# Kernel tuning notes

Measured on AMD Instinct MI355X. Metric: run time of the kernel, lower is better.

The kernel has to match this reference:

```python
"""Hybrid bidirectional encoder trunk: 4 pre-norm residual layers plus a final RMSNorm.

Even layers: one combined input projection feeding two parallel head groups:
  A) LongNet-style dilated sliding-window attention (12 heads; every head runs the
     three (window, dilation) configs (128,1), (512,4), (2048,16) with keys gathered
     by stride, and the three branch outputs are merged by their softmax denominators),
  B) FNet-style Fourier mixing on 4 channel groups (real part of the 2-D DFT over
     positions x group channels, then a per-group linear map).
  Outputs are concatenated into one output projection.
Odd layers: differential attention (8 heads, two softmax maps whose difference weights
  the values, learned lambda, per-head RMSNorm).
Every layer: RMSNorm + squared-ReLU MLP.
T5 relative-position bias (32 buckets, one table shared by all layers; columns
partitioned among the 12 A heads and the 8 C heads) is added to all attention logits.

Inputs: x (BATCH, SEQ, D_MODEL) float32 plus parameters; output (BATCH, SEQ, D_MODEL).
"""
import math
import jax, jax.numpy as jnp
from jax import lax

D_MODEL = 2048
BATCH = 1
SEQ = 8192
DEPTH = 4

HEAD_DIM = 128
N_MIX_HEADS = D_MODEL // HEAD_DIM
A_HEADS = 3 * N_MIX_HEADS // 4
A_WIDTH = A_HEADS * HEAD_DIM
B_GROUPS = N_MIX_HEADS - A_HEADS
B_GROUP_DIM = HEAD_DIM
B_WIDTH = B_GROUPS * B_GROUP_DIM
EVEN_IN_WIDTH = 3 * A_WIDTH + B_WIDTH
DILATED_CONFIGS = ((128, 1), (512, 4), (2048, 16))
C_HEADS = D_MODEL // (2 * HEAD_DIM)
C_QK_WIDTH = C_HEADS * 2 * HEAD_DIM
C_V_DIM = 2 * HEAD_DIM
ODD_IN_WIDTH = 2 * C_QK_WIDTH + C_HEADS * C_V_DIM
D_FF = 4 * D_MODEL
NUM_BUCKETS = 32
MAX_DISTANCE = 1024
BIAS_HEADS = A_HEADS + C_HEADS
Q_BLOCK = 128
NORM_EPS = 1e-6
NEG_INF = -1e30
N_EVEN = (DEPTH + 1) // 2
N_ODD = DEPTH // 2


def rmsnorm(x, g):
    xf = x.astype(jnp.float32)
    y = xf * lax.rsqrt(jnp.mean(xf * xf, axis=-1, keepdims=True) + NORM_EPS)
    return (y * g.astype(jnp.float32)).astype(x.dtype)


def t5_bucket(rel):
    """Bidirectional T5 bucket of rel = key_pos - query_pos (int32)."""
    half = NUM_BUCKETS // 2
    base = jnp.where(rel > 0, half, 0)
    n = jnp.abs(rel)
    max_exact = half // 2
    nf = jnp.maximum(n, 1).astype(jnp.float32)
    large = max_exact + (jnp.log(nf / max_exact) / math.log(MAX_DISTANCE / max_exact)
                         * (half - max_exact)).astype(jnp.int32)
    large = jnp.minimum(large, half - 1)
    return base + jnp.where(n < max_exact, n, large)


def dilated_branch(q, k, v, table_a, window, dil):
    """Centred dilated window: offsets 0, +-dil, ..., +-window/2. q,k,v: (B,S,H,Dh).
    Returns output (B,S,H,Dh) float32 and log-sum-exp (B,S,H)."""
    B, S, H, Dh = q.shape
    half = window // (2 * dil)
    qb = half
    L = S // dil
    nb = -(-L // qb)
    Lp = nb * qb

    def to_cls(t):
        t = t.reshape(B, L, dil, H, Dh).transpose(0, 2, 1, 3, 4)
        return jnp.pad(t, ((0, 0), (0, 0), (0, Lp - L), (0, 0), (0, 0)))

    def band(t):
        tp = jnp.pad(t, ((0, 0), (0, 0), (qb, qb), (0, 0), (0, 0)))
        tp = tp.reshape(B, dil, nb + 2, qb, H, Dh)
        return jnp.concatenate([tp[:, :, :-2], tp[:, :, 1:-1], tp[:, :, 2:]], axis=3)

    qblk = to_cls(q).reshape(B, dil, nb, qb, H, Dh)
    kband = band(to_cls(k))
    vband = band(to_cls(v)).astype(jnp.float32)

    qi = jnp.arange(qb)
    kj = jnp.arange(3 * qb)
    rel = kj[None, :] - qb - qi[:, None]
    t_key = jnp.arange(nb)[:, None] * qb + kj[None, :] - qb
    key_ok = (t_key >= 0) & (t_key < L)
    mask = (jnp.abs(rel) <= half)[None] & key_ok[:, None, :]
    bias = table_a.astype(jnp.float32)[t5_bucket(rel * dil)].transpose(2, 0, 1)

    logits = jnp.einsum('bcnqhd,bcnkhd->bcnhqk', qblk, kband).astype(jnp.float32)
    logits = logits * (1.0 / math.sqrt(Dh)) + bias[None, None, None]
    logits = jnp.where(mask[None, None, :, None], logits, NEG_INF)
    m = jnp.max(logits, axis=-1, keepdims=True)
    p = jnp.exp(logits - m)
    den = jnp.sum(p, axis=-1)
    o = jnp.einsum('bcnhqk,bcnkhd->bcnqhd', p, vband)
    o = o / den.transpose(0, 1, 2, 4, 3)[..., None]
    lse = (m[..., 0] + jnp.log(den)).transpose(0, 1, 2, 4, 3)

    o = o.reshape(B, dil, Lp, H, Dh)[:, :, :L].transpose(0, 2, 1, 3, 4).reshape(B, S, H, Dh)
    lse = lse.reshape(B, dil, Lp, H)[:, :, :L].transpose(0, 2, 1, 3).reshape(B, S, H)
    return o, lse


def dilated_attention(q, k, v, table_a):
    outs, lses = [], []
    for window, dil in DILATED_CONFIGS:
        o, l = dilated_branch(q, k, v, table_a, window, dil)
        outs.append(o)
        lses.append(l)
    w = jax.nn.softmax(jnp.stack(lses, axis=0), axis=0)
    return jnp.sum(w[..., None] * jnp.stack(outs, axis=0), axis=0)


def fourier_mix(u, w_f):
    """u: (B,S,B_WIDTH) -> Re DFT2 over (positions, group channels), per-group linear map."""
    B, S, _ = u.shape
    g = u.reshape(B, S, B_GROUPS, B_GROUP_DIM).astype(jnp.float32)
    f = jnp.fft.fft2(g, axes=(1, 3), norm='ortho').real
    return jnp.einsum('bsgc,gce->bsge', f, w_f.astype(jnp.float32)).reshape(B, S, B_WIDTH)


def even_mixer(h, w_in, w_f, w_out, table):
    B, S, _ = h.shape
    proj = h @ w_in
    qa = proj[..., :A_WIDTH].reshape(B, S, A_HEADS, HEAD_DIM)
    ka = proj[..., A_WIDTH:2 * A_WIDTH].reshape(B, S, A_HEADS, HEAD_DIM)
    va = proj[..., 2 * A_WIDTH:3 * A_WIDTH].reshape(B, S, A_HEADS, HEAD_DIM)
    ub = proj[..., 3 * A_WIDTH:]
    oa = dilated_attention(qa, ka, va, table[:, :A_HEADS]).reshape(B, S, A_WIDTH)
    ob = fourier_mix(ub, w_f)
    return jnp.concatenate([oa, ob], axis=-1).astype(h.dtype) @ w_out


def diff_attention(h, w_qkv, w_out, lq1, lk1, lq2, lk2, subln_g, table, layer_idx):
    B, S, _ = h.shape
    lambda_init = 0.8 - 0.6 * math.exp(-0.3 * layer_idx)
    proj = h @ w_qkv
    q = proj[..., :C_QK_WIDTH].reshape(B, S, C_HEADS, 2, HEAD_DIM)
    k = proj[..., C_QK_WIDTH:2 * C_QK_WIDTH].reshape(B, S, C_HEADS, 2, HEAD_DIM)
    v = proj[..., 2 * C_QK_WIDTH:].reshape(B, S, C_HEADS, C_V_DIM).astype(jnp.float32)
    f32 = jnp.float32
    lam = (jnp.exp(jnp.sum(lq1.astype(f32) * lk1.astype(f32)))
           - jnp.exp(jnp.sum(lq2.astype(f32) * lk2.astype(f32))) + lambda_init)
    table_c = table[:, A_HEADS:].astype(f32)
    nqb = S // Q_BLOCK
    qblocks = jnp.moveaxis(q.reshape(B, nqb, Q_BLOCK, C_HEADS, 2, HEAD_DIM), 1, 0)
    kpos = jnp.arange(S)
    scale = 1.0 / math.sqrt(HEAD_DIM)

    def one_block(args):
        qb, i = args
        qpos = i * Q_BLOCK + jnp.arange(Q_BLOCK)
        rel = kpos[None, :] - qpos[:, None]
        bias = table_c[t5_bucket(rel)].transpose(2, 0, 1)
        logits = jnp.einsum('bqhcd,bkhcd->bhcqk', qb, k).astype(f32) * scale
        p = jax.nn.softmax(logits + bias[None, :, None], axis=-1)
        a = p[:, :, 0] - lam * p[:, :, 1]
        return jnp.einsum('bhqk,bkhe->bqhe', a, v)

    o = lax.map(one_block, (qblocks, jnp.arange(nqb)))
    o = jnp.moveaxis(o, 0, 1).reshape(B, S, C_HEADS, C_V_DIM)
    o = rmsnorm(o, subln_g) * (1.0 - lambda_init)
    return o.reshape(B, S, C_HEADS * C_V_DIM).astype(h.dtype) @ w_out


def sqrelu_mlp(h, w1, w2):
    return jnp.square(jax.nn.relu(h @ w1)) @ w2


def setup_inputs(seed: int = 0) -> dict:
    key = jax.random.key(seed)
    ks = jax.random.split(key, 20)
    f32 = jnp.float32
    nrm = lambda k, shape, s: jax.random.normal(k, shape, f32) * s
    return {
        'x': nrm(ks[0], (BATCH, SEQ, D_MODEL), 1.0),
        'norm_mix_g': 1.0 + nrm(ks[1], (DEPTH, D_MODEL), 0.02),
        'norm_ffn_g': 1.0 + nrm(ks[2], (DEPTH, D_MODEL), 0.02),
        'norm_final_g': 1.0 + nrm(ks[3], (D_MODEL,), 0.02),
        'rel_bias_table': nrm(ks[4], (NUM_BUCKETS, BIAS_HEADS), 0.3),
        'w_in_even': nrm(ks[5], (N_EVEN, D_MODEL, EVEN_IN_WIDTH), D_MODEL ** -0.5),
        'w_fnet': nrm(ks[6], (N_EVEN, B_GROUPS, B_GROUP_DIM, B_GROUP_DIM), B_GROUP_DIM ** -0.5),
        'w_out_even': nrm(ks[7], (N_EVEN, D_MODEL, D_MODEL), D_MODEL ** -0.5),
        'w_qkv_odd': nrm(ks[8], (N_ODD, D_MODEL, ODD_IN_WIDTH), D_MODEL ** -0.5),
        'lambda_q1': nrm(ks[9], (N_ODD, HEAD_DIM), 0.1),
        'lambda_k1': nrm(ks[10], (N_ODD, HEAD_DIM), 0.1),
        'lambda_q2': nrm(ks[11], (N_ODD, HEAD_DIM), 0.1),
        'lambda_k2': nrm(ks[12], (N_ODD, HEAD_DIM), 0.1),
        'subln_g': 1.0 + nrm(ks[13], (N_ODD, C_V_DIM), 0.02),
        'w_out_odd': nrm(ks[14], (N_ODD, D_MODEL, D_MODEL), D_MODEL ** -0.5),
        'w_ff1': nrm(ks[15], (DEPTH, D_MODEL, D_FF), D_MODEL ** -0.5),
        'w_ff2': nrm(ks[16], (DEPTH, D_FF, D_MODEL), 0.5 * D_FF ** -0.5),
    }


def reference(x, norm_mix_g, norm_ffn_g, norm_final_g, rel_bias_table, w_in_even, w_fnet,
              w_out_even, w_qkv_odd, lambda_q1, lambda_k1, lambda_q2, lambda_k2, subln_g,
              w_out_odd, w_ff1, w_ff2):
    for i in range(DEPTH):
        h = rmsnorm(x, norm_mix_g[i])
        j = i // 2
        if i % 2 == 0:
            x = x + even_mixer(h, w_in_even[j], w_fnet[j], w_out_even[j], rel_bias_table)
        else:
            x = x + diff_attention(h, w_qkv_odd[j], w_out_odd[j], lambda_q1[j], lambda_k1[j],
                                   lambda_q2[j], lambda_k2[j], subln_g[j], rel_bias_table, i)
        x = x + sqrelu_mlp(rmsnorm(x, norm_ffn_g[i]), w_ff1[i], w_ff2[i])
    return rmsnorm(x, norm_final_g)
```

## Files before the change

### kernel.hip

```cpp
#include <hip/hip_runtime.h>
#include <hip/hip_bf16.h>
#include <hip/hip_cooperative_groups.h>
#include <cstdio>
#include <cstdint>
namespace cg = cooperative_groups;

namespace pg8 {
#define PG8_LAS __attribute__((address_space(3)))
typedef unsigned short bf16_t;
typedef short bf16x8 __attribute__((ext_vector_type(8)));
typedef float f32x4 __attribute__((ext_vector_type(4)));
typedef unsigned u32x4 __attribute__((ext_vector_type(4)));
constexpr int BM = 256, BK = 64, HALF = 128, HTB = HALF * BK * 2  , STAGE_BYTES = 8 * HTB, NXCD = 8, WGM = 8;

__host__ __device__ __forceinline__ int lds_byte(int r, int c) { const int st = (r >> 4) * 2 + (c >> 5), rr = r & 15, cc = c & 31, ob = rr * 64 + cc * 2; return st * 1024 + (ob ^ (((ob >> 9) & 1) << 5)); }
__host__ __device__ __forceinline__ void stage_rc(int b, int& R, int& C) { const int st = b / 1024, sb = b % 1024, swz = sb ^ (((sb >> 9) & 1) << 5); R = (st >> 1) * 16 + swz / 64; C = (st & 1) * 32 + (swz % 64) / 2; }
__host__ __device__ __forceinline__ int perm32(int rho) { const int n = rho >> 4, i = rho & 15; return 8 * (i >> 2) + 4 * n + (i & 3); }

struct Unit { int pm, pn, kc; };
struct Gemm { const bf16_t* A; const bf16_t* Bt; int lda, ldb, K; int bsplit_pm = 1 << 30; int bsplit_off = 0; };

struct Order {
    int nM, nN, nK, nwg, tot, G, c;
    __device__ void init(int M, int N, int nK_, int G_, int c_) { nM = M / BM; nN = N / BM; nK = nK_; nwg = nM * nN; tot = nwg * nK; G = G_; c = c_; }
// ... 251 lines not shown
}
__device__ __forceinline__ int v_st(int k, int c) { const int kk = (k & ~0xC) | ((k & 4) << 1) | ((k & 8) >> 1); return ((kk >> 3) * 4 + (c >> 5)) * 512 + ((kk & 7) * 32 + (c & 31)) * 2; }
__device__ __forceinline__ int v_rd_base(int lane) { return ((lane & 3) << 3) | (((lane >> 2) & 3) << 6) | (((lane >> 4) & 1) << 5) | (((lane >> 5) & 1) << 8); }
constexpr int v_rd_off(int d0, int ks, int half) { return d0 * 512 + ks * 4096 + half * 2048; }
template <int OFF> __device__ __forceinline__ s16x4 tr_read(int vb) {
  s16x4 r; asm volatile("ds_read_b64_tr_b16 %0, %1 offset:%2" : "=&v"(r) : "v"(vb), "i"(OFF) : "memory"); return r;
}
template <int D0> __device__ __forceinline__ void pv_one(f32x16& od, int vb, bf16x8 pa0, bf16x8 pa1, bf16x8 pa2, bf16x8 pa3) {
  const s16x4 l0 = tr_read<v_rd_off(D0, 0, 0)>(vb), h0 = tr_read<v_rd_off(D0, 0, 1)>(vb), l1 = tr_read<v_rd_off(D0, 1, 0)>(vb), h1 = tr_read<v_rd_off(D0, 1, 1)>(vb);
  const s16x4 l2 = tr_read<v_rd_off(D0, 2, 0)>(vb), h2 = tr_read<v_rd_off(D0, 2, 1)>(vb), l3 = tr_read<v_rd_off(D0, 3, 0)>(vb), h3 = tr_read<v_rd_off(D0, 3, 1)>(vb);
  asm volatile("s_waitcnt lgkmcnt(0)" ::: "memory"); SBAR();
#define PK(L, H) (bf16x8){L[0], L[1], L[2], L[3], H[0], H[1], H[2], H[3]}
  od = __builtin_amdgcn_mfma_f32_32x32x16_bf16(pa0, PK(l0, h0), od, 0, 0, 0);
  od = __builtin_amdgcn_mfma_f32_32x32x16_bf16(pa1, PK(l1, h1), od, 0, 0, 0);
  od = __builtin_amdgcn_mfma_f32_32x32x16_bf16(pa2, PK(l2, h2), od, 0, 0, 0);
  od = __builtin_amdgcn_mfma_f32_32x32x16_bf16(pa3, PK(l3, h3), od, 0, 0, 0);
#undef PK
}
__device__ __forceinline__ void pv_d0(f32x16* o, int vb, bf16x8 pa0, bf16x8 pa1, bf16x8 pa2, bf16x8 pa3) {
  pv_one<0>(o[0], vb, pa0, pa1, pa2, pa3); pv_one<1>(o[1], vb, pa0, pa1, pa2, pa3); pv_one<2>(o[2], vb, pa0, pa1, pa2, pa3); pv_one<3>(o[3], vb, pa0, pa1, pa2, pa3);
}
template <int KS> __device__ __forceinline__ void pv_ks(f32x16* o, int vb, bf16x8 pa) {
  const s16x4 l0 = tr_read<v_rd_off(0, KS, 0)>(vb), h0 = tr_read<v_rd_off(0, KS, 1)>(vb), l1 = tr_read<v_rd_off(1, KS, 0)>(vb), h1 = tr_read<v_rd_off(1, KS, 1)>(vb);
  const s16x4 l2 = tr_read<v_rd_off(2, KS, 0)>(vb), h2 = tr_read<v_rd_off(2, KS, 1)>(vb), l3 = tr_read<v_rd_off(3, KS, 0)>(vb), h3 = tr_read<v_rd_off(3, KS, 1)>(vb);
  asm volatile("s_waitcnt lgkmcnt(0)" ::: "memory"); SBAR();
#define PK(L, H) (bf16x8){L[0], L[1], L[2], L[3], H[0], H[1], H[2], H[3]}
  o[0] = __builtin_amdgcn_mfma_f32_32x32x16_bf16(pa, PK(l0, h0), o[0], 0, 0, 0);
  o[1] = __builtin_amdgcn_mfma_f32_32x32x16_bf16(pa, PK(l1, h1), o[1], 0, 0, 0);
  o[2] = __builtin_amdgcn_mfma_f32_32x32x16_bf16(pa, PK(l2, h2), o[2], 0, 0, 0);
  o[3] = __builtin_amdgcn_mfma_f32_32x32x16_bf16(pa, PK(l3, h3), o[3], 0, 0, 0);
#undef PK
}

__device__ __forceinline__ int t5_bucket(int rel) {
  const int base = rel > 0 ? 16 : 0; const int n = rel < 0 ? -rel : rel;
  const int v = n < 8 ? n : (n < 15 ? 8 : (n < 27 ? 9 : (n < 50 ? 10 : (n < 91 ? 11 : (n < 166 ? 12 : (n < 305 ? 13 : (n < 559 ? 14 : 15)))))));
  return base + v;
}

template <int MODE>
__device__ __forceinline__ void attn_core(const bf16* __restrict__ Qw, const bf16* __restrict__ Kh, const bf16* __restrict__ Vh, const long ldk,
                                          const int kbeg, const int NT, const int L, const int qrow, const int qw0,
                                          const float* tab, const int taboff, const float cL, const float cR,
                                          char* lds, f32x16 (&o)[4], float& l_out, float& m_out) {
  using St = Stage<bf16>;
  int tid_ = threadIdx.x; asm volatile("" : "+v"(tid_));
  const int tid = tid_, wid = __builtin_amdgcn_readfirstlane(tid >> 6), lane = tid & 63, r32 = lane & 31, hi = lane >> 5;
  bf16* V_lds = (bf16*)lds; bf16* K_lds = (bf16*)(lds + 2 * SHM_V);
  float* ws = (float*)(lds + LDS_WS) + wid * 64; float* al_l = ws + 32;
  float m_reg = (MODE == 0) ? 0.f : -1e30f, l_reg = 0; bf16x8 qr[8];
#pragma unroll
  for (int d = 0; d < 4; ++d) o[d] = f32x16{};
#pragma unroll
  for (int d0 = 0; d0 < 8; ++d0) qr[d0] = St::ld8(Qw + d0 * 16);
  const int sr = tid >> 4, sc = (tid & 15) * 8, vst0 = v_st(sr, sc), vst1 = v_st(32 + sr, sc);
  const int vb0 = (int)(uintptr_t)V_lds + v_rd_base(lane);
  struct { typename St::T vs0, vs1, ks0, ks1; } sr_[2];
#define CLAMPR(x) ((x) < 0 ? 0 : ((x) > L - 1 ? L - 1 : (x)))
#define SLOAD(i, j) do { const int k0_ = kbeg + (j) * KVBLK; const long ra_ = (long)CLAMPR(k0_ + sr) * ldk + sc, rb_ = (long)CLAMPR(k0_ + 32 + sr) * ldk + sc; \
    sr_[i].vs0 = St::ld8(Vh + ra_); sr_[i].vs1 = St::ld8(Vh + rb_); sr_[i].ks0 = St::ld8(Kh + ra_); sr_[i].ks1 = St::ld8(Kh + rb_); } while (0)
#define SWRITE(b, i) do { *(bf16x8*)((char*)V_lds + (b) * SHM_V + vst0) = St::tobf(sr_[i].vs0);          \
    *(bf16x8*)((char*)V_lds + (b) * SHM_V + vst1) = St::tobf(sr_[i].vs1); int kc = sc * 2;               \
    *(bf16x8*)((char*)K_lds + (b) * SHM_K + KSWZ(sr, kc)) = St::tobf(sr_[i].ks0);                       \
    *(bf16x8*)((char*)K_lds + (b) * SHM_K + KSWZ(32 + sr, kc)) = St::tobf(sr_[i].ks1); } while (0)
#define SWAIT() asm volatile("s_waitcnt vmcnt(4)" ::: "memory")
#define RESC(a) do { if (__any((a) < 1.f)) { if (hi == 0) al_l[r32] = (a); asm volatile("s_waitcnt lgkmcnt(0)" ::: "memory"); \
    for (int d = 0; d < 4; ++d) for (int r = 0; r < 16; ++r) o[d][r] *= al_l[crow(r, hi)]; } } while (0)
#define FILLP(P0, P1, v) do { _Pragma("unroll") for (int r = 0; r < 16; ++r) { P0[r] = (v); P1[r] = (v); } } while (0)
#define LOOKP(P0, P1, k0_) do { const float* tp_ = tab + ((k0_) - qrow + taboff + 4 * hi); \
    _Pragma("unroll") for (int r = 0; r < 16; ++r) { P0[r] = tp_[(r & 3) + 8 * (r >> 2)]; P1[r] = tp_[32 + (r & 3) + 8 * (r >> 2)]; } } while (0)
#ifdef EXP_SIMPLEINIT
#define INIT0(P0, P1, k0_) FILLP(P0, P1, cL)
#else
#define INIT0(P0, P1, k0_) do { if (k0_ + 63 - qw0 <= -559 || k0_ - qw0 - 31 >= 559) { const float cc_ = ((k0_ < qw0) ? cL : cR) - m_reg; FILLP(P0, P1, cc_); } \
    else { LOOKP(P0, P1, k0_); _Pragma("unroll") for (int r = 0; r < 16; ++r) { P0[r] -= m_reg; P1[r] -= m_reg; } } } while (0)
#endif
#define PSM(P0, P1, mn_, al_, first_) do { if (MODE == 0) partialSM0(P0, P1, m_reg, al_, first_); else partialSM(P0, P1, m_reg, mn_, al_); } while (0)
#define INITP(P0, P1, j) do { const int k0_ = kbeg + (j) * KVBLK; \
    if (MODE == 0) { INIT0(P0, P1, k0_); } \
    else { if (k0_ < 0 || k0_ >= L || k0_ - qw0 - 31 > 64 || k0_ + 63 - qw0 < -64) { FILLP(P0, P1, NEGBIG); live_ = false; } else LOOKP(P0, P1, k0_); } } while (0)
  f32x16 pA0, pA1, pB0, pB1; float mnA, mnB, alA, alB; bf16x8 pa0, pa1, pa2, pa3;
  constexpr int SE = 0, SO = 1;
  SLOAD(SE, 0); asm volatile("s_waitcnt vmcnt(0)" ::: "memory"); SWRITE(0, SE); __syncthreads();
  bool live_ = true; INITP(pA0, pA1, 0); qkt(pA0, pA1, K_lds, qr, r32, hi); PSM(pA0, pA1, mnA, alA, true);
  SLOAD(SO, 1); if (2 < NT) SLOAD(SE, 2);
  SWAIT(); SWRITE(1, SO); __syncthreads();
  for (int j = 1; j + 1 < NT; j += 2) {
    SBAR(); live_ = true; INITP(pB0, pB1, j);
    SBAR(); qkt(pB0, pB1, (bf16*)((char*)K_lds + SHM_K), qr, r32, hi);
    finishSM(pA0, pA1, alA, l_reg, pa0, pa1, pa2, pa3); SBAR();
    SLOAD(SO, j + 2); SBAR();
    pv_d0(o, vb0, pa0, pa1, pa2, pa3); PSM(pB0, pB1, mnB, alB, false);
    __syncthreads(); SWAIT(); SWRITE(0, SE);
    RESC(alB); __syncthreads();
    SBAR(); live_ = true; INITP(pA0, pA1, j + 1);
    SBAR(); qkt(pA0, pA1, K_lds, qr, r32, hi);
    finishSM(pB0, pB1, alB, l_reg, pa0, pa1, pa2, pa3); SBAR();
    if (j + 3 < NT) SLOAD(SE, j + 3); SBAR();
    pv_d0(o, vb0 + (int)SHM_V, pa0, pa1, pa2, pa3); PSM(pA0, pA1, mnA, alA, false);
    __syncthreads(); SWAIT(); SWRITE(1, SO);
    RESC(alA); __syncthreads();
  }
  SBAR(); live_ = true; INITP(pB0, pB1, NT - 1);
  SBAR(); qkt(pB0, pB1, (bf16*)((char*)K_lds + SHM_K), qr, r32, hi);
  finishSM(pA0, pA1, alA, l_reg, pa0, pa1, pa2, pa3); SBAR();
  pv_d0(o, vb0, pa0, pa1, pa2, pa3); PSM(pB0, pB1, mnB, alB, false);
  __syncthreads(); RESC(alB);
  finishSM(pB0, pB1, alB, l_reg, pa0, pa1, pa2, pa3); SBAR();
  pv_d0(o, vb0 + (int)SHM_V, pa0, pa1, pa2, pa3);
  l_out = l_reg; m_out = m_reg;
#undef CLAMPR
#undef SLOAD
#undef SWRITE
#undef SWAIT
#undef RESC
#undef FILLP
#undef LOOKP
#undef INITP
#undef PSM
#undef INIT0
}
}
namespace att3 {
using namespace att;
constexpr int VBUF = 32768, KBUF = 16384;
constexpr int L_V = 0, L_K = 2 * VBUF, L_XM = L_K + 2 * KBUF, L_XP = L_XM + 2048, L_WS = L_XP + 32768, L_TAB = L_WS + 2048, L_END = L_TAB + 8192;
__device__ __forceinline__ void attn_core3(const bf16* __restrict__ Qw, const bf16* __restrict__ Kh, const bf16* __restrict__ Vh, const long ldk, const int NT,
                                           const int qrow, const int qw0, const float* tab, const float cL, const float cR, char* lds, f32x16 (&o)[4], float& l_out) {
  using St = Stage<bf16>;
  constexpr float THR2 = THR * 1.4426950408889634f;
  int tid_ = threadIdx.x; asm volatile("" : "+v"(tid_));
  const int tid = tid_, wid = __builtin_amdgcn_readfirstlane(tid >> 6), lane = tid & 63, r32 = lane & 31, hi = lane >> 5, vh = wid & 1;
  char* V_lds = lds + L_V; char* K_lds = lds + L_K;
  float* xm = (float*)(lds + L_XM); char* xp = lds + L_XP;
  float* al_l = (float*)(lds + L_WS) + wid * 64;
  float m_reg = 0.f, l_reg = 0.f, pm_own; bf16x8 qr[8];
#pragma unroll
  for (int d = 0; d < 4; ++d) o[d] = f32x16{};
#pragma unroll
  for (int d0 = 0; d0 < 8; ++d0) qr[d0] = St::ld8(Qw + d0 * 16);
  const int vb0 = (int)(uintptr_t)V_lds + vh * 16384 + v_rd_base(lane);
  typedef __attribute__((address_space(3))) unsigned lds_u32; typedef __attribute__((address_space(3))) char lds_c;
  lds_c* const kdst = (lds_c*)K_lds + wid * 1024; lds_c* const vdst = (lds_c*)V_lds + wid * 1024;
  const int r8_ = (lane >> 2) & 7;
  const unsigned lk_off = (unsigned)(((lane >> 4) * (int)ldk + (((lane & 15) ^ ((wid * 4 + (lane >> 4)) & 7)) * 8)) * 2);
  const unsigned lv_off = (unsigned)((((r8_ & 3) + 8 * (r8_ >> 2)) * (int)ldk + 32 * (lane >> 5) + 8 * (lane & 3)) * 2);
#define DMA_K(t, kbuf) do { _Pragma("unroll") for (int i = 0; i < 2; ++i) { const char* sb_ = (const char*)Kh + ((long)((t) * KVBLK + wid * 4 + 32 * i) * ldk) * 2; \
      __builtin_amdgcn_global_load_lds((const unsigned*)(sb_ + lk_off), (lds_u32*)(kdst + (kbuf) * KBUF + i * 8192), 16, 0, 0); } } while (0)
#define DMA_V(t, vbuf) do { _Pragma("unroll") for (int i = 0; i < 4; ++i) { const int S_ = (wid >> 1) + 4 * (i & 1); \
      const char* sb_ = (const char*)Vh + ((long)((t) * KVBLK + 16 * (S_ >> 1) + 4 * (S_ & 1)) * ldk + (i >> 1) * 128 + 64 * (wid & 1)) * 2; \
      __builtin_amdgcn_global_load_lds((const unsigned*)(sb_ + lv_off), (lds_u32*)(vdst + (vbuf) * VBUF + i * 8192), 16, 0, 0); } } while (0)
#define WAITBAR() asm volatile("s_waitcnt vmcnt(0) lgkmcnt(0)\n\ts_barrier" ::: "memory")
#define INIT3(P, t) do { const int k0_ = (t) * KVBLK + 32 * vh; \
    if (k0_ + 31 - qw0 <= -559 || k0_ - qw0 - 31 >= 559) { const float cc_ = ((k0_ < qw0) ? cL : cR) - m_reg; _Pragma("unroll") for (int r = 0; r < 16; ++r) P[r] = cc_; } \
    else { const float* tp_ = tab + (k0_ - qrow + 1024 + 4 * hi); _Pragma("unroll") for (int r = 0; r < 16; ++r) P[r] = tp_[(r & 3) + 8 * (r >> 2)] - m_reg; } } while (0)
#define ROWMAX3(P, xbuf) do { float pmx = P[0]; _Pragma("unroll") for (int r = 1; r < 16; ++r) pmx = fmaxf(pmx, P[r]); \
    auto rr = __builtin_amdgcn_permlane32_swap(__float_as_uint(pmx), __float_as_uint(pmx), false, false); pm_own = fmaxf(__uint_as_float(rr[0]), __uint_as_float(rr[1])); \
    if (hi == 0) xm[(xbuf) * 256 + wid * 32 + r32] = pm_own; } while (0)
#define PACK3(P, B, OUT) do { unsigned a0 = cvtpk(P[B + 0], P[B + 1]), a1 = cvtpk(P[B + 2], P[B + 3]), b0 = cvtpk(P[B + 4], P[B + 5]), b1 = cvtpk(P[B + 6], P[B + 7]); \
    auto r0 = __builtin_amdgcn_permlane32_swap(a0, b0, false, false); auto r1 = __builtin_amdgcn_permlane32_swap(a1, b1, false, false); \
    u32x4 w = {r0[0], r1[0], r0[1], r1[1]}; OUT = *reinterpret_cast<bf16x8*>(&w); } while (0)
#define STAGE3(j, PC, PN, EV, FIRST_, LAST_) do { \
    if (!(LAST_) && (j) + 2 < NT) DMA_K((j) + 2, (EV) ? 0 : 1); \
    DMA_V((j), (EV) ? 0 : 1); \
    bf16x8 qX, qY; if (!(FIRST_)) { qX = *(const bf16x8*)(xp + ((EV) ? 1 : 0) * 16384 + (wid ^ 1) * 2048 + lane * 32); qY = *(const bf16x8*)(xp + ((EV) ? 1 : 0) * 16384 + (wid ^ 1) * 2048 + lane * 32 + 16); } \
    const float pmx_ = fmaxf(pm_own, xm[((EV) ? 0 : 1) * 256 + (wid ^ 1) * 32 + r32]); float alpha = 1.f; \
    if (FIRST_) { m_reg = pmx_; _Pragma("unroll") for (int r = 0; r < 16; ++r) PC[r] -= pmx_; } \
    else if (!__builtin_expect(__all(pmx_ <= THR2), 1)) { const float dl = fmaxf(pmx_, 0.f); m_reg += dl; alpha = __builtin_amdgcn_exp2f(-dl); _Pragma("unroll") for (int r = 0; r < 16; ++r) PC[r] -= dl; } \
    if (!(LAST_)) { INIT3(PN, (j) + 1); \
      const char* kb_ = K_lds + ((EV) ? 1 : 0) * KBUF; \
      _Pragma("unroll") for (int d0 = 0; d0 < 8; ++d0) { const int cb = (d0 * 16 + hi * 8) * 2; \
        const bf16x8 bk = *reinterpret_cast<const bf16x8*>(kb_ + KSWZ(32 * vh + r32, cb)); PN = __builtin_amdgcn_mfma_f32_32x32x16_bf16(bk, qr[d0], PN, 0, 0, 0); \
        PC[2 * d0] = __builtin_amdgcn_exp2f(PC[2 * d0]); PC[2 * d0 + 1] = __builtin_amdgcn_exp2f(PC[2 * d0 + 1]); } } \
    else { _Pragma("unroll") for (int r = 0; r < 16; ++r) PC[r] = __builtin_amdgcn_exp2f(PC[r]); } \
    { bf16x8 a0_, a1_, a2_, a3_; const int vbb_ = vb0 + ((EV) ? 1 : 0) * VBUF; \
      if (!(FIRST_)) { a0_ = vh ? qX : paX; a1_ = vh ? qY : paY; a2_ = vh ? paX : qX; a3_ = vh ? paY : qY; pv_ks<0>(o, vbb_, a0_); } \
      if (!(LAST_)) ROWMAX3(PN, (EV) ? 1 : 0); \
      if (!(FIRST_)) pv_ks<1>(o, vbb_, a1_); \
      { float ps = 0.f; _Pragma("unroll") for (int r = 0; r < 16; ++r) ps += PC[r]; \
        auto rr = __builtin_amdgcn_permlane32_swap(__float_as_uint(ps), __float_as_uint(ps), false, false); ps = __uint_as_float(rr[0]) + __uint_as_float(rr[1]); l_reg = l_reg * alpha + ps; } \
      if (!(FIRST_)) pv_ks<2>(o, vbb_, a2_); \
      PACK3(PC, 0, paX); \
      if (!(FIRST_)) pv_ks<3>(o, vbb_, a3_); \
      PACK3(PC, 8, paY); \
      *(bf16x8*)(xp + ((EV) ? 0 : 1) * 16384 + wid * 2048 + lane * 32) = paX; *(bf16x8*)(xp + ((EV) ? 0 : 1) * 16384 + wid * 2048 + lane * 32 + 16) = paY; } \
    if (__any(alpha < 1.f)) { if (hi == 0) al_l[r32] = alpha; asm volatile("s_waitcnt lgkmcnt(0)" ::: "memory"); \
      _Pragma("unroll") for (int d = 0; d < 4; ++d) _Pragma("unroll") for (int r = 0; r < 16; ++r) o[d][r] *= al_l[crow(r, hi)]; } \
// ... 113 lines not shown
}

template <bool OUTF32>
__device__ __forceinline__ void rms_row(const float* xrow, const float* g, void* orow, int lane) {
    const f32x4* xr = (const f32x4*)xrow + lane; const f32x4* gr = (const f32x4*)g + lane;
    f32x4 v[8]; float s = 0.f;
#pragma unroll
    for (int j = 0; j < 8; ++j) { v[j] = xr[64 * j]; s += (v[j].x * v[j].x + v[j].y * v[j].y) + (v[j].z * v[j].z + v[j].w * v[j].w); }
    const float rstd = 1.f / sqrtf(wave_sum(s) * (1.f / DM) + NORM_EPS);
#pragma unroll
    for (int j = 0; j < 8; ++j) { const f32x4 gg = gr[64 * j]; const f32x4 y = v[j] * rstd * gg;
        if (OUTF32) ((f32x4*)orow)[lane + 64 * j] = y;
        else { v2u w; w.x = pk2(y.x, y.y); w.y = pk2(y.z, y.w); ((v2u*)orow)[lane + 64 * j] = w; } }
}
__device__ __forceinline__ void rms_pair_row(const float* x, const float* g, bf16r* Hh, bf16r* HPM, int t, int lane) {
    const f32x4* xa = (const f32x4*)(x + (size_t)t * DM) + lane; const f32x4* xb = (const f32x4*)(x + (size_t)(t + 4096) * DM) + lane; const f32x4* gr = (const f32x4*)g + lane;
    f32x4 a[8], b[8]; float sa = 0.f, sb = 0.f;
#pragma unroll
    for (int j = 0; j < 8; ++j) { a[j] = xa[64 * j]; b[j] = xb[64 * j]; sa += (a[j].x * a[j].x + a[j].y * a[j].y) + (a[j].z * a[j].z + a[j].w * a[j].w); sb += (b[j].x * b[j].x + b[j].y * b[j].y) + (b[j].z * b[j].z + b[j].w * b[j].w); }
    const float ra = 1.f / sqrtf(wave_sum(sa) * (1.f / DM) + NORM_EPS), rb = 1.f / sqrtf(wave_sum(sb) * (1.f / DM) + NORM_EPS);
#pragma unroll
    for (int j = 0; j < 8; ++j) { const f32x4 gg = gr[64 * j]; const f32x4 ya = a[j] * ra * gg, yb = b[j] * rb * gg, yp = ya + yb, ym = ya - yb; v2u w;
        w.x = pk2(ya.x, ya.y); w.y = pk2(ya.z, ya.w); ((v2u*)(Hh + (size_t)t * DM))[lane + 64 * j] = w;
        w.x = pk2(yb.x, yb.y); w.y = pk2(yb.z, yb.w); ((v2u*)(Hh + (size_t)(t + 4096) * DM))[lane + 64 * j] = w;
        w.x = pk2(yp.x, yp.y); w.y = pk2(yp.z, yp.w); ((v2u*)(HPM + (size_t)t * DM))[lane + 64 * j] = w;
        w.x = pk2(ym.x, ym.y); w.y = pk2(ym.z, ym.w); ((v2u*)(HPM + (size_t)(t + 4096) * DM))[lane + 64 * j] = w; }
}
__device__ __forceinline__ void rms_pair_phase(const float* x, const float* g, bf16r* Hh, bf16r* HPM, int gw, int NGW, int lane) {
    asm volatile("" : "+v"(lane));
#pragma unroll 2
    for (int t = gw; t < SEQ / 2; t += NGW) rms_pair_row(x, g, Hh, HPM, t, lane);
}
template <bool OUTF32>
__device__ __forceinline__ void rms_phase(const float* x, const float* g, void* out, int gw, int NGW, int lane) {
    asm volatile("" : "+v"(lane));
#pragma unroll 2
    for (int m = gw; m < SEQ; m += NGW) rms_row<OUTF32>(x + (size_t)m * DM, g, OUTF32 ? (void*)((float*)out + (size_t)m * DM) : (void*)((bf16r*)out + (size_t)m * DM), lane);
}

__device__ __forceinline__ void diff_attn_unit(int h, int c, int qb, const att::bf16* PROJ, float* T, const float* table, char* lds, bool build_tab) {
    using namespace att3;
    int tid_ = threadIdx.x; asm volatile("" : "+v"(tid_));
    const int tid = tid_, wid = __builtin_amdgcn_readfirstlane(tid >> 6), lane = tid & 63, r32 = lane & 31, hi = lane >> 5, g = wid >> 1;
    float* tab = (float*)(lds + L_TAB);
    constexpr float LOG2E = 1.4426950408889634f;
    __syncthreads();
    if (build_tab) for (int i = tid; i < 2048; i += 512) tab[i] = table[t5_bucket(i - 1024) * 20 + 12 + h] * LOG2E;
    const float cL = table[15 * 20 + 12 + h] * LOG2E, cR = table[31 * 20 + 12 + h] * LOG2E;
    __syncthreads();
    const int q0 = qb * 128, qw0 = q0 + g * 32, qrow = qw0 + r32;
    const bf16* Qw = PROJ + (size_t)qrow * OD_N + h * 256 + c * 128 + hi * 8;
    const bf16* Kh = PROJ + 2048 + h * 256 + c * 128;
    const bf16* Vh = PROJ + 4096 + h * 256;
    f32x16 o[4]; float l;
    attn_core3(Qw, Kh, Vh, (long)OD_N, SEQ / 64, qrow, qw0, tab, cL, cR, lds, o, l);
    {
        int t2 = threadIdx.x; asm volatile("" : "+v"(t2));
        const int wid2 = __builtin_amdgcn_readfirstlane(t2 >> 6), lane2 = t2 & 63, r2 = lane2 & 31, hi2 = lane2 >> 5;
        float* xm = (float*)(lds + L_XM); float* li_l = (float*)(lds + L_WS) + wid2 * 64;
        if (hi2 == 0) xm[wid2 * 32 + r2] = l;
        __syncthreads();
        if (hi2 == 0) li_l[r2] = l + xm[(wid2 ^ 1) * 32 + r2];
        asm volatile("s_waitcnt lgkmcnt(0)" ::: "memory");
        float* Tw = T + (size_t)c * SEQ * DM + (size_t)(qb * 128 + (wid2 >> 1) * 32 + 4 * hi2) * DM + h * 256 + (wid2 & 1) * 128 + r2;
#pragma unroll
        for (int r = 0; r < 16; ++r) { const float rl = __builtin_amdgcn_rcpf(li_l[crow(r, hi2)]); float* Tr = Tw + (size_t)((r & 3) + 8 * (r >> 2)) * DM;
#pragma unroll
            for (int d0 = 0; d0 < 4; ++d0) Tr[d0 * 32] = o[d0][r] * rl; }
        __syncthreads();
    }
}
__device__ __forceinline__ void diff_post_row(const float* T, bf16r* CAT, const float* subg, float lam, float post, int m, int lane) {
    const f32x4* t0 = (const f32x4*)(T + (size_t)m * DM) + lane; const f32x4* t1 = (const f32x4*)(T + (size_t)SEQ * DM + (size_t)m * DM) + lane;
#pragma unroll
    for (int hh = 0; hh < 8; ++hh) {
        const f32x4 a = t0[64 * hh], b = t1[64 * hh]; const f32x4 d = a - b * lam;
        const float ss = wave_sum((d.x * d.x + d.y * d.y) + (d.z * d.z + d.w * d.w));
        const float sc = post / sqrtf(ss * (1.f / 256.f) + NORM_EPS);
        const f32x4 gg = *((const f32x4*)subg + lane); const f32x4 y = d * sc * gg;
        v2u w; w.x = pk2(y.x, y.y); w.y = pk2(y.z, y.w); *((v2u*)(CAT + (size_t)m * DM + 256 * hh) + lane) = w;
    }
}

__device__ __forceinline__ void dil_attn_unit(int head, int br, int cls, int qb, const att::bf16* QKV, bf16r* OB, float* LSE, const float* table, char* lds) {
    using namespace att;
    int tid_ = threadIdx.x; asm volatile("" : "+v"(tid_));
    const int tid = tid_, wid = __builtin_amdgcn_readfirstlane(tid >> 6), lane = tid & 63, r32 = lane & 31, hi = lane >> 5;
    const int dil = br == 0 ? 1 : (br == 1 ? 4 : 16), L = SEQ / dil;
    float* tab = (float*)(lds + LDS_TAB);
    __syncthreads();
    for (int i = tid; i < 640; i += 512) tab[i] = table[(br * 12 + head) * 640 + i];
    __syncthreads();
    const int q0 = qb * 256, qw0 = q0 + wid * 32, qrow = qw0 + r32;
    const bf16* Qw = QKV + ((size_t)qrow * dil + cls) * EV_QKV + head * 128 + hi * 8;
    const bf16* Kh = QKV + (size_t)cls * EV_QKV + 1536 + head * 128;
    const bf16* Vh = QKV + (size_t)cls * EV_QKV + 3072 + head * 128;
    f32x16 o[4]; float l, m;
    attn_core<1>(Qw, Kh, Vh, (long)EV_QKV * dil, q0 - 64, 6, L, qrow, qw0, tab, 320, 0.f, 0.f, lds, o, l, m);
    float* li_l = (float*)(lds + LDS_WS) + wid * 64;
    if (hi == 0) { li_l[r32] = l; LSE[((size_t)br * SEQ + (size_t)qrow * dil + cls) * 12 + head] = m * CL2 + log2f(l); }
    asm volatile("s_waitcnt lgkmcnt(0)" ::: "memory");
    bf16r* Ow = OB + (size_t)br * SEQ * 1536 + head * 128 + r32;
#pragma unroll
    for (int r = 0; r < 16; ++r) { const int orow = crow(r, hi); const float rl = __builtin_amdgcn_rcpf(li_l[orow]); const size_t pos = (size_t)(qw0 + orow) * dil + cls;
#pragma unroll
        for (int d0 = 0; d0 < 4; ++d0) Ow[pos * 1536 + d0 * 32] = (bf16r)f2bf(o[d0][r] * rl); }
    __syncthreads();
}
#define XB_TMO      128
#define XB_XCNT(j)  (256  + 64 * (j))
#define XB_XSUB(j)  (1280 + 64 * (j))
#define XB_XGEN(j)  (2304 + 64 * (j))
#define XB_TOP      3328
#define XB_TOPGEN   3392
#define XCD_BAR_WORDS 3456
#define XB_SPIN_CAP (1u << 22)

__device__ __forceinline__ unsigned xb_ld(unsigned* p)              { return __hip_atomic_load(p, __ATOMIC_RELAXED, __HIP_MEMORY_SCOPE_AGENT); }
__device__ __forceinline__ unsigned xb_add(unsigned* p, unsigned v) { return __hip_atomic_fetch_add(p, v, __ATOMIC_RELAXED, __HIP_MEMORY_SCOPE_AGENT); }
__device__ __forceinline__ unsigned xb_xcc_id() { return (unsigned)__builtin_amdgcn_s_getreg((3 << 11) | 20) & 0xFu; }
#define XB_SPIN(cond, bar) do { unsigned _sp = 0; while (cond) { __builtin_amdgcn_s_sleep(1); \
    if ((++_sp & 255u) == 0u) { if (xb_ld(&(bar)[XB_TMO])) break; if (_sp > XB_SPIN_CAP) { atomicAdd(&(bar)[XB_TMO], 1u); break; } } } } while (0)

struct XcdBarrier {
    unsigned* bar; unsigned x;
    volatile LAS unsigned* st;
};

__device__ __forceinline__ XcdBarrier xcd_barrier_post(unsigned* bar, volatile LAS unsigned* st) {
    XcdBarrier b; b.bar = bar; b.x = xb_xcc_id(); b.st = st;
    if (threadIdx.x == 0) (void)xb_add(&bar[XB_XCNT(b.x)], 1u);
    return b;
}
__device__ __forceinline__ void xcd_barrier_complete(unsigned* bar, unsigned x, unsigned& nloc, unsigned& nx) {
    const unsigned G = gridDim.x * gridDim.y * gridDim.z;
    unsigned sum, cnt, mine, sp = 0u;
    for (;;) {
        sum = 0u; cnt = 0u; mine = 0u;
#pragma unroll
        for (unsigned j = 0; j < 16; ++j) { const unsigned c = xb_ld(&bar[XB_XCNT(j)]); sum += c; cnt += (c > 0u) ? 1u : 0u; mine = (j == x) ? c : mine; }
        if (sum == G) break;
        __builtin_amdgcn_s_sleep(1);
        if ((++sp & 255u) == 0u) { if (xb_ld(&bar[XB_TMO])) break; if (sp > XB_SPIN_CAP) { atomicAdd(&bar[XB_TMO], 1u); break; } }
    }
    nloc = mine > 0u ? mine : 1u; nx = cnt > 0u ? cnt : 1u;
}

__device__ __forceinline__ void xcd_barrier(const XcdBarrier& b) {
    asm volatile("s_waitcnt vmcnt(0)" ::: "memory");
    __syncthreads();
    if (threadIdx.x == 0) {
        unsigned* bar = b.bar;
        __builtin_amdgcn_s_waitcnt(0);
        unsigned nloc = b.st[0], nx = b.st[1];
        if (nloc == 0u) { xcd_barrier_complete(bar, b.x, nloc, nx); b.st[0] = nloc; b.st[1] = nx; }
        const unsigned old = xb_add(&bar[XB_XSUB(b.x)], 1u);
        const unsigned gen = old / nloc;
        if (old + 1u == (gen + 1u) * nloc) {
            __builtin_amdgcn_fence(__ATOMIC_RELEASE, "agent");
            asm volatile("s_waitcnt vmcnt(0)" ::: "memory");
            const unsigned og = xb_add(&bar[XB_TOP], 1u);
            const unsigned tg = og / nx;
            if (og + 1u == (tg + 1u) * nx) xb_add(&bar[XB_TOPGEN], 1u);
            else XB_SPIN(xb_ld(&bar[XB_TOPGEN]) == tg, bar);
            __builtin_amdgcn_fence(__ATOMIC_ACQUIRE, "agent");
            xb_add(&bar[XB_XGEN(b.x)], 1u);
// ... 83 lines not shown
        const int j = tid & 255, kh = tid >> 8;
        float acc[32];
#pragma unroll
        for (int i = 0; i < 32; ++i) acc[i] = 0.f;
        const float* wc = WCS + ((size_t)(l * 4 + g) * 128) * 256 + j;
        for (int c = 0; c < 128; ++c) { const float w = wc[c * 256];
#pragma unroll
            for (int q = 0; q < 8; ++q) { const f32x4 a4 = *(const LAS f32x4*)(As + c * 68 + kh * 32 + 4 * q); acc[4 * q] += a4.x * w; acc[4 * q + 1] += a4.y * w; acc[4 * q + 2] += a4.z * w; acc[4 * q + 3] += a4.w * w; } }
        bf16r* dst = (bf16r*)(ws + WS_WIN_E + (size_t)l * 22 * MiB) + (size_t)(4608 + (j >> 7) * 512 + g * 128 + (j & 127)) * 2048 + k0 + kh * 32;
#pragma unroll
        for (int q = 0; q < 4; ++q) { v4u o; o.x = pk2(acc[8 * q], acc[8 * q + 1]); o.y = pk2(acc[8 * q + 2], acc[8 * q + 3]); o.z = pk2(acc[8 * q + 4], acc[8 * q + 5]); o.w = pk2(acc[8 * q + 6], acc[8 * q + 7]); *(v4u*)(dst + 8 * q) = o; }
    }
    GSYNC();
#endif

#pragma unroll 1
    for (int layer = 0; layer < NLAYER; ++layer) {
        const int lj = layer >> 1; const bool even = (layer & 1) == 0;
        const float* resid_base = (layer == 0) ? x_in : out;
        if (even) {
            const bf16r* WIN = (const bf16r*)(ws + WS_WIN_E + (size_t)lj * 22 * MiB);
            bf16r* QKV = (bf16r*)(ws + WS_PROJ); bf16r* YT = (bf16r*)(ws + WS_YT);
            { pg8::Gemm g{H, WIN, DM, DM, DM}; pg8::Order S; S.init(SEQ, EV_QKV, 1, G, bx);
              pg8::EpiBf16<0, false> E{QKV, EV_QKV, 0};
#ifndef SKIP_G0
              pg8::gemm_phase<pg8::EpiBf16<0, false>, pg8::Order, true, true>(ldsl, g, S, E);
#endif
            }
            { pg8::Gemm g{WIN + (size_t)EV_QKV * DM, (const bf16r*)(ws + WS_HPM), DM, DM, DM}; pg8::Order S; S.init(1024, SEQ, 1, G, (bx + G / 2) % G);
              pg8::EpiBf16<0, true> E{YT, 16384, 4096};
#ifndef SKIP_G1
              pg8::gemm_phase<pg8::EpiBf16<0, true>, pg8::Order, true, true>(ldsl, g, S, E);
#endif
            }
            GSYNC();
            { pg8::Gemm g{DFT, YT, 8192, 16384, 2048, 16, 8192}; pg8::Order S; S.init(SEQ, 512, 4, G, bx);
              pg8::EpiPart E{(float*)(ws + WS_PART), 512, (size_t)SEQ * 512};
#ifndef SKIP_G2
              pg8::gemm_phase<pg8::EpiPart, pg8::Order, true, true>(ldsl, g, S, E);
#endif
            }
            for (int rep2_ = 0; rep2_ < PROBE_DIL; ++rep2_)
            for (int u = bx; u < 12 * 3 * 32; u += G) {
                const int qbc = u & 31, hb = u >> 5, head = hb % 12, br = hb / 12; const int nqb = br == 0 ? 32 : (br == 1 ? 8 : 2);
#ifndef SKIP_DIL
                dil_attn_unit(head, br, qbc / nqb, qbc % nqb, (const att::bf16*)QKV, (bf16r*)(ws + WS_OB), (float*)(ws + WS_LSE), (const float*)(ws + WS_DTAB), (char*)lds);
#endif
            }
            GSYNC();
            {
                const bf16r* OB = (const bf16r*)(ws + WS_OB); const float* LSE = (const float*)(ws + WS_LSE); const float* PART = (const float*)(ws + WS_PART);
                int lane_m = lane; asm volatile("" : "+v"(lane_m));
#pragma unroll 2
                for (int m = gw; m < SEQ; m += NGW) {
#pragma unroll
                    for (int i = 0; i < 3; ++i) { const int v = lane_m + 64 * i, head = v >> 4;
                        const float l0 = LSE[((size_t)0 * SEQ + m) * 12 + head], l1 = LSE[((size_t)1 * SEQ + m) * 12 + head], l2 = LSE[((size_t)2 * SEQ + m) * 12 + head];
                        const float mx = fmaxf(l0, fmaxf(l1, l2)); float w0 = __builtin_amdgcn_exp2f(l0 - mx), w1 = __builtin_amdgcn_exp2f(l1 - mx), w2 = __builtin_amdgcn_exp2f(l2 - mx);
                        const float inv = 1.f / (w0 + w1 + w2); w0 *= inv; w1 *= inv; w2 *= inv;
                        const v4u a = *(const v4u*)(OB + ((size_t)0 * SEQ + m) * 1536 + v * 8), b = *(const v4u*)(OB + ((size_t)1 * SEQ + m) * 1536 + v * 8), c = *(const v4u*)(OB + ((size_t)2 * SEQ + m) * 1536 + v * 8);
                        v4u o;
#pragma unroll
                        for (int q = 0; q < 4; ++q) { const float lo = w0 * bf2f((unsigned short)(a[q] & 0xffff)) + w1 * bf2f((unsigned short)(b[q] & 0xffff)) + w2 * bf2f((unsigned short)(c[q] & 0xffff));
                            const float hi2 = w0 * bf2f((unsigned short)(a[q] >> 16)) + w1 * bf2f((unsigned short)(b[q] >> 16)) + w2 * bf2f((unsigned short)(c[q] >> 16)); o[q] = pk2(lo, hi2); }
                        *(v4u*)(CAT + (size_t)m * DM + v * 8) = o; }
                    { f32x4 s0 = (f32x4){0.f, 0.f, 0.f, 0.f}, s1 = s0;
#pragma unroll
                      for (int kc = 0; kc < 4; ++kc) { const float* p = PART + ((size_t)kc * SEQ + m) * 512 + lane_m * 8; s0 += *(const f32x4*)p; s1 += *(const f32x4*)(p + 4); }
                      v4u o; o.x = pk2(s0.x, s0.y); o.y = pk2(s0.z, s0.w); o.z = pk2(s1.x, s1.y); o.w = pk2(s1.z, s1.w);
                      *(v4u*)(CAT + (size_t)m * DM + 1536 + lane_m * 8) = o; }
                }
            }
            GSYNC();
        } else {
            const bf16r* WQ = (const bf16r*)(ws + WS_WQKV_O + (size_t)lj * 24 * MiB);
            bf16r* PROJ = (bf16r*)(ws + WS_PROJ);
            { pg8::Gemm g{H, WQ, DM, DM, DM}; pg8::Order S; S.init(SEQ, OD_N, 1, G, bx);
              pg8::EpiBf16<0, false> E{PROJ, OD_N, 0};
#ifndef SKIP_G3
              pg8::gemm_phase<pg8::EpiBf16<0, false>, pg8::Order, true, true>(ldsl, g, S, E);
#endif
            }
            GSYNC();
            for (int rep_ = 0; rep_ < PROBE_ATT; ++rep_)
            for (int u = bx; u < 1024; u += G) {
#ifndef SKIP_DIFF
                diff_attn_unit(u & 7, u >> 9, (u >> 3) & 63, (const att::bf16*)PROJ, (float*)(ws + WS_T), table, (char*)lds, (u == bx) || (G & 7) != 0);
#endif
            }
            GSYNC();
            {
                const float lambda_init = (layer == 1) ? 0.3555090676f : 0.5560582042f;
                int lane_p = lane; asm volatile("" : "+v"(lane_p));
                const float* lq1 = args.in[9] + lj * 128; const float* lk1 = args.in[10] + lj * 128; const float* lq2 = args.in[11] + lj * 128; const float* lk2 = args.in[12] + lj * 128;
                const float sa = wave_sum(lq1[lane_p] * lk1[lane_p] + lq1[lane_p + 64] * lk1[lane_p + 64]);
                const float sb = wave_sum(lq2[lane_p] * lk2[lane_p] + lq2[lane_p + 64] * lk2[lane_p + 64]);
                const float lam = expf(sa) - expf(sb) + lambda_init;
#pragma unroll 2
                for (int m = gw; m < SEQ; m += NGW) diff_post_row((const float*)(ws + WS_T), CAT, args.in[13] + lj * 256, lam, 1.f - lambda_init, m, lane_p);
            }
            GSYNC();
        }
        { pg8::Gemm g{CAT, (const bf16r*)(ws + WS_WOUT + (size_t)layer * 8 * MiB), DM, DM, DM}; pg8::Order S; S.init(SEQ, DM, 1, G, bx);
          pg8::EpiRes E{resid_base, out, DM};
#ifndef SKIP_G4
          pg8::gemm_phase<pg8::EpiRes, pg8::Order, true, true>(ldsl, g, S, E);
#endif
            }
        GSYNC();
        rms_phase<false>(out, g_ffn + layer * DM, H, gw, NGW, lane);
        GSYNC();
        for (int rep1_ = 0; rep1_ < PROBE_FF1; ++rep1_) { pg8::Gemm g{H, (const bf16r*)(ws + WS_WFF1 + (size_t)layer * 32 * MiB), DM, DM, DM}; pg8::Order S; S.init(SEQ, DFF, 1, G, bx);
          pg8::EpiBf16<2, false> E{(bf16r*)(ws + WS_HID), DFF, 0};
#ifndef SKIP_G5
          pg8::gemm_phase<pg8::EpiBf16<2, false>, pg8::Order, true, true>(ldsl, g, S, E);
#endif
            }
        GSYNC();
        { pg8::Gemm g{(const bf16r*)(ws + WS_HID), (const bf16r*)(ws + WS_WFF2 + (size_t)layer * 32 * MiB), DFF, DFF, DFF}; pg8::Order S; S.init(SEQ, DM, 1, G, bx);
          pg8::EpiRes E{out, out, DM};
#ifndef SKIP_G6
          pg8::gemm_phase<pg8::EpiRes, pg8::Order, true, true>(ldsl, g, S, E);
#endif
            }
        GSYNC();
        if (layer < NLAYER - 1) { if (layer & 1) rms_pair_phase(out, g_mix + (layer + 1) * DM, H, (bf16r*)(ws + WS_HPM), gw, NGW, lane); else rms_phase<false>(out, g_mix + (layer + 1) * DM, H, gw, NGW, lane); GSYNC(); }
        else rms_phase<true>(out, g_fin, out, gw, NGW, lane);
    }
}

extern "C" void kernel_launch(void* const* d_in, const int* in_sizes, int n_in, void* d_out, int out_size, void* d_ws, size_t ws_size, hipStream_t stream) {
    static int grid = 0;
    if (grid == 0) {
        if (n_in != 17 || out_size != SEQ * DM || ws_size < WS_TOTAL) { fprintf(stderr, "kernel_launch: unexpected shapes: n_in %d out %d ws %zu (need %zu)\n", n_in, out_size, ws_size, (size_t)WS_TOTAL); grid = -1; return; }
        int dev = 0, cus = 0, per_cu = 0;
        (void)hipGetDevice(&dev); (void)hipDeviceGetAttribute(&cus, hipDeviceAttributeMultiprocessorCount, dev);
        if (hipFuncSetAttribute((const void*)mega_fwd, hipFuncAttributeMaxDynamicSharedMemorySize, LDS_BYTES) != hipSuccess) { fprintf(stderr, "kernel_launch: hipFuncSetAttribute failed\n"); grid = -1; return; }
        if (hipOccupancyMaxActiveBlocksPerMultiprocessor(&per_cu, (const void*)mega_fwd, 512, LDS_BYTES) != hipSuccess || per_cu < 1) { fprintf(stderr, "kernel_launch: occupancy query says %d\n", per_cu); per_cu = 1; }
        (void)hipGetLastError();
        grid = cus * per_cu;
    }
    if (grid < 0) return;
    Args a{};
    for (int i = 0; i < 17; ++i) a.in[i] = (const float*)d_in[i];
    a.out = (float*)d_out; a.ws = (unsigned char*)d_ws;
    void* kargs[] = {&a};
    const hipError_t e = hipLaunchCooperativeKernel((const void*)mega_fwd, dim3(grid), dim3(512), kargs, LDS_BYTES, stream);
    if (e != hipSuccess) fprintf(stderr, "kernel_launch: cooperative launch failed: %s (grid %d)\n", hipGetErrorString(e), grid);
}
```

Baseline: 6.000 ms.

## Fuse differential-attention post-norm into attention units and skip dead QK tiles

When the grid has 256 workgroups, the workgroup that computes the second softmax map for a (head, query block) unit immediately runs the subtraction, per-head RMSNorm and bf16 write for that block. This removes a separate grid-wide pass and one grid synchronisation. It relies on the same workgroup having already produced the first-map unit for that block, which holds only under the u += G mapping when G == 256. Separately, in non-zero MODE the QK^T MMA is skipped for key tiles that are fully masked out. Lambda is now computed once before the loop and made wave-uniform.

```diff
diff --git a/kernel.hip b/kernel.hip
--- a/kernel.hip
+++ b/kernel.hip
@@ -357,19 +357,19 @@
   f32x16 pA0, pA1, pB0, pB1; float mnA, mnB, alA, alB; bf16x8 pa0, pa1, pa2, pa3;
   constexpr int SE = 0, SO = 1;
   SLOAD(SE, 0); asm volatile("s_waitcnt vmcnt(0)" ::: "memory"); SWRITE(0, SE); __syncthreads();
-  bool live_ = true; INITP(pA0, pA1, 0); qkt(pA0, pA1, K_lds, qr, r32, hi); PSM(pA0, pA1, mnA, alA, true);
+  bool live_ = true; INITP(pA0, pA1, 0); if (MODE == 0 || live_) qkt(pA0, pA1, K_lds, qr, r32, hi); PSM(pA0, pA1, mnA, alA, true);
   SLOAD(SO, 1); if (2 < NT) SLOAD(SE, 2);
   SWAIT(); SWRITE(1, SO); __syncthreads();
   for (int j = 1; j + 1 < NT; j += 2) {
     SBAR(); live_ = true; INITP(pB0, pB1, j);
-    SBAR(); qkt(pB0, pB1, (bf16*)((char*)K_lds + SHM_K), qr, r32, hi);
+    SBAR(); if (MODE == 0 || live_) qkt(pB0, pB1, (bf16*)((char*)K_lds + SHM_K), qr, r32, hi);
     finishSM(pA0, pA1, alA, l_reg, pa0, pa1, pa2, pa3); SBAR();
     SLOAD(SO, j + 2); SBAR();
     pv_d0(o, vb0, pa0, pa1, pa2, pa3); PSM(pB0, pB1, mnB, alB, false);
     __syncthreads(); SWAIT(); SWRITE(0, SE);
     RESC(alB); __syncthreads();
     SBAR(); live_ = true; INITP(pA0, pA1, j + 1);
-    SBAR(); qkt(pA0, pA1, K_lds, qr, r32, hi);
+    SBAR(); if (MODE == 0 || live_) qkt(pA0, pA1, K_lds, qr, r32, hi);
     finishSM(pB0, pB1, alB, l_reg, pa0, pa1, pa2, pa3); SBAR();
     if (j + 3 < NT) SLOAD(SE, j + 3); SBAR();
     pv_d0(o, vb0 + (int)SHM_V, pa0, pa1, pa2, pa3); PSM(pA0, pA1, mnA, alA, false);
@@ -377,7 +377,7 @@
     RESC(alA); __syncthreads();
   }
   SBAR(); live_ = true; INITP(pB0, pB1, NT - 1);
-  SBAR(); qkt(pB0, pB1, (bf16*)((char*)K_lds + SHM_K), qr, r32, hi);
+  SBAR(); if (MODE == 0 || live_) qkt(pB0, pB1, (bf16*)((char*)K_lds + SHM_K), qr, r32, hi);
   finishSM(pA0, pA1, alA, l_reg, pa0, pa1, pa2, pa3); SBAR();
   pv_d0(o, vb0, pa0, pa1, pa2, pa3); PSM(pB0, pB1, mnB, alB, false);
   __syncthreads(); RESC(alB);
@@ -657,6 +657,22 @@
     }
 }
 
+__device__ __forceinline__ void diff_post_block(const float* T, bf16r* CAT, const float* subg, float lam, float post, int h, int qb) {
+    int t_ = threadIdx.x; asm volatile("" : "+v"(t_));
+    const int wid = __builtin_amdgcn_readfirstlane(t_ >> 6), lane = t_ & 63;
+    asm volatile("s_waitcnt vmcnt(0)" ::: "memory"); __syncthreads();
+    const f32x4 gg = *((const f32x4*)subg + lane);
+    const float* t0 = T + ((size_t)qb * 128 + wid * 16) * DM + h * 256 + 4 * lane; const float* t1 = t0 + (size_t)SEQ * DM;
+    bf16r* cw = CAT + ((size_t)qb * 128 + wid * 16) * DM + h * 256 + 4 * lane;
+#pragma unroll 4
+    for (int i = 0; i < 16; ++i) {
+        const f32x4 a = *(const f32x4*)(t0 + (size_t)i * DM), b = *(const f32x4*)(t1 + (size_t)i * DM); const f32x4 d = a - b * lam;
+        const float ss = wave_sum((d.x * d.x + d.y * d.y) + (d.z * d.z + d.w * d.w));
+        const float sc = post / sqrtf(ss * (1.f / 256.f) + NORM_EPS); const f32x4 y = d * sc * gg;
+        v2u w; w.x = pk2(y.x, y.y); w.y = pk2(y.z, y.w); *(v2u*)(cw + (size_t)i * DM) = w;
+    }
+}
+
 __device__ __forceinline__ void dil_attn_unit(int head, int br, int cls, int qb, const att::bf16* QKV, bf16r* OB, float* LSE, const float* table, char* lds) {
     using namespace att;
     int tid_ = threadIdx.x; asm volatile("" : "+v"(tid_));
@@ -906,24 +922,27 @@
 #endif
             }
             GSYNC();
-            for (int rep_ = 0; rep_ < PROBE_ATT; ++rep_)
+            const float lambda_init = (layer == 1) ? 0.3555090676f : 0.5560582042f;
+            float lam;
+            { int lane_p = lane; asm volatile("" : "+v"(lane_p));
+              const float* lq1 = args.in[9] + lj * 128; const float* lk1 = args.in[10] + lj * 128; const float* lq2 = args.in[11] + lj * 128; const float* lk2 = args.in[12] + lj * 128;
+              const float sa = wave_sum(lq1[lane_p] * lk1[lane_p] + lq1[lane_p + 64] * lk1[lane_p + 64]);
+              const float sb = wave_sum(lq2[lane_p] * lk2[lane_p] + lq2[lane_p + 64] * lk2[lane_p + 64]);
+              lam = __builtin_bit_cast(float, __builtin_amdgcn_readfirstlane(__builtin_bit_cast(int, expf(sa) - expf(sb) + lambda_init))); }
+            const bool fused_post = (G == 256);
             for (int u = bx; u < 1024; u += G) {
 #ifndef SKIP_DIFF
                 diff_attn_unit(u & 7, u >> 9, (u >> 3) & 63, (const att::bf16*)PROJ, (float*)(ws + WS_T), table, (char*)lds, (u == bx) || (G & 7) != 0);
+                if (fused_post && (u >> 9) == 1) diff_post_block((const float*)(ws + WS_T), CAT, args.in[13] + lj * 256, lam, 1.f - lambda_init, u & 7, (u >> 3) & 63);
 #endif
             }
             GSYNC();
-            {
-                const float lambda_init = (layer == 1) ? 0.3555090676f : 0.5560582042f;
+            if (!fused_post) {
                 int lane_p = lane; asm volatile("" : "+v"(lane_p));
-                const float* lq1 = args.in[9] + lj * 128; const float* lk1 = args.in[10] + lj * 128; const float* lq2 = args.in[11] + lj * 128; const float* lk2 = args.in[12] + lj * 128;
-                const float sa = wave_sum(lq1[lane_p] * lk1[lane_p] + lq1[lane_p + 64] * lk1[lane_p + 64]);
-                const float sb = wave_sum(lq2[lane_p] * lk2[lane_p] + lq2[lane_p + 64] * lk2[lane_p + 64]);
-                const float lam = expf(sa) - expf(sb) + lambda_init;
 #pragma unroll 2
                 for (int m = gw; m < SEQ; m += NGW) diff_post_row((const float*)(ws + WS_T), CAT, args.in[13] + lj * 256, lam, 1.f - lambda_init, m, lane_p);
-            }
-            GSYNC();
+                GSYNC();
+            }
         }
         { pg8::Gemm g{CAT, (const bf16r*)(ws + WS_WOUT + (size_t)layer * 8 * MiB), DM, DM, DM}; pg8::Order S; S.init(SEQ, DM, 1, G, bx);
           pg8::EpiRes E{resid_base, out, DM};
```

Result: no change. 5.970 ms (median of 2 runs) (-0.5%).
